# Performance work log

Hardware: AMD Instinct MI355X
Metric: run time of the kernel (lower is better)

## Reference

```python
"""Hybrid decoder trunk: DEPTH layers of a Griffin-style parallel-branch block.

Each layer: h = RMSNorm(x); one combined input projection of h whose columns are
partitioned into (conv v, conv B, conv C, conv SiLU-gate z, q, k, v, attn SiLU-gate z,
branch merge-gate logits). Branch A is an LFM2-style short gated convolution
B * conv3(C * v) (causal depthwise, width 3); branch B is sliding-window (128)
grouped-query attention with per-head learned sinks, QK-norm and no positional
encoding, computed over banded 128-position blocks. Each branch output is multiplied
by SiLU of its own gate path, projected to D_MODEL, the two are merged with
per-channel sigmoid gates computed from h, then one output projection and the
residual add.

Inputs: x (BATCH, SEQ, D_MODEL) float32 plus per-layer stacked parameters.
Output: (BATCH, SEQ, D_MODEL).
"""
import jax, jax.numpy as jnp
from jax import lax
import numpy as np

D_MODEL = 1024
BATCH = 4
SEQ = 4096
DEPTH = 4

CONV_WIDTH = D_MODEL
CONV_K = 3
N_Q_HEADS = 16
N_KV_HEADS = 4
HEAD_DIM = 64
ATTN_WIDTH = N_Q_HEADS * HEAD_DIM
KV_WIDTH = N_KV_HEADS * HEAD_DIM
WINDOW = 128
BLOCK = 128
N_BRANCHES = 2
EPS = 1e-6
NEG_INF = -1e30

IN_SIZES = (CONV_WIDTH, CONV_WIDTH, CONV_WIDTH, CONV_WIDTH,
            ATTN_WIDTH, KV_WIDTH, KV_WIDTH, ATTN_WIDTH,
            N_BRANCHES * D_MODEL)
IN_COLS = sum(IN_SIZES)
SPLIT_POINTS = tuple(int(c) for c in np.cumsum(IN_SIZES)[:-1])


def rms_norm(x, g):
    xf = x.astype(jnp.float32)
    y = xf * lax.rsqrt(jnp.mean(xf * xf, axis=-1, keepdims=True) + EPS)
    return (y * g.astype(jnp.float32)).astype(x.dtype)


def causal_depthwise_conv(u, w):
    s = u.shape[1]
    up = jnp.pad(u, ((0, 0), (CONV_K - 1, 0), (0, 0)))
    y = up[:, 0:s] * w[0]
    for k in range(1, CONV_K):
        y = y + up[:, k:k + s] * w[k]
    return y


def sliding_window_attention(q, k, v, sinks):
    b, s = q.shape[0], q.shape[1]
    nb = s // BLOCK
    g = N_Q_HEADS // N_KV_HEADS
    qb = q.reshape(b, nb, BLOCK, N_KV_HEADS, g, HEAD_DIM)

    def band(t):
        tb = t.reshape(b, nb, BLOCK, N_KV_HEADS, HEAD_DIM)
        prev = jnp.pad(tb[:, :-1], ((0, 0), (1, 0), (0, 0), (0, 0), (0, 0)))
        return jnp.concatenate([prev, tb], axis=2)

    kb, vb = band(k), band(v)
    scale = HEAD_DIM ** -0.5
    scores = jnp.einsum('bnqhgd,bnkhd->bnhgqk', qb.astype(jnp.float32),
                        kb.astype(jnp.float32)) * scale
    blk = jnp.arange(nb)[:, None, None]
    q_pos = blk * BLOCK + jnp.arange(BLOCK)[None, :, None]
    k_pos = (blk - 1) * BLOCK + jnp.arange(2 * BLOCK)[None, None, :]
    diff = q_pos - k_pos
    valid = (diff >= 0) & (diff < WINDOW) & (k_pos >= 0)
    scores = jnp.where(valid[None, :, None, None], scores, NEG_INF)
    sink = sinks.astype(jnp.float32).reshape(N_KV_HEADS, g)[None, None, :, :, None, None]
    m = jnp.maximum(jnp.max(scores, axis=-1, keepdims=True), sink)
    p = jnp.exp(scores - m)
    p = p / (jnp.sum(p, axis=-1, keepdims=True) + jnp.exp(sink - m))
    out = jnp.einsum('bnhgqk,bnkhd->bnqhgd', p.astype(v.dtype), vb)
    return out.reshape(b, s, ATTN_WIDTH)


def hybrid_layer(x, norm_g, w_in, conv_w, q_norm_g, k_norm_g, sinks,
                 w_conv_out, w_attn_out, gate_b, w_out):
    b, s, _ = x.shape
    h = rms_norm(x, norm_g)
    u = jnp.einsum('bsd,dc->bsc', h, w_in)
    v_c, b_c, c_c, z_c, q, k, v, z_a, gate_logits = jnp.split(u, SPLIT_POINTS, axis=-1)

    y_c = b_c * causal_depthwise_conv(c_c * v_c, conv_w)
    y_c = y_c * jax.nn.silu(z_c)
    y_a = jnp.einsum('bsc,cd->bsd', y_c, w_conv_out)

    q = rms_norm(q.reshape(b, s, N_Q_HEADS, HEAD_DIM), q_norm_g)
    k = rms_norm(k.reshape(b, s, N_KV_HEADS, HEAD_DIM), k_norm_g)
    v = v.reshape(b, s, N_KV_HEADS, HEAD_DIM)
    o = sliding_window_attention(q, k, v, sinks) * jax.nn.silu(z_a)
    y_b = jnp.einsum('bsc,cd->bsd', o, w_attn_out)

    gates = jax.nn.sigmoid(gate_logits + gate_b)
    g_a, g_b = jnp.split(gates, N_BRANCHES, axis=-1)
    merged = g_a * y_a + g_b * y_b
    return x + jnp.einsum('bsd,de->bse', merged, w_out)


def setup_inputs(seed: int = 0) -> dict:
    key = jax.random.key(seed)
    ks = jax.random.split(key, 12)
    f32 = jnp.float32
    x = jax.random.normal(ks[0], (BATCH, SEQ, D_MODEL), f32)
    norm_g = 1.0 + 0.05 * jax.random.normal(ks[1], (DEPTH, D_MODEL), f32)
    w_in = jax.random.normal(ks[2], (DEPTH, D_MODEL, IN_COLS), f32) * D_MODEL ** -0.5
    conv_w = jax.random.normal(ks[3], (DEPTH, CONV_K, CONV_WIDTH), f32) * CONV_K ** -0.5
    q_norm_g = 1.0 + 0.05 * jax.random.normal(ks[4], (DEPTH, HEAD_DIM), f32)
    k_norm_g = 1.0 + 0.05 * jax.random.normal(ks[5], (DEPTH, HEAD_DIM), f32)
    sinks = 0.5 * jax.random.normal(ks[6], (DEPTH, N_Q_HEADS), f32)
    w_conv_out = jax.random.normal(ks[7], (DEPTH, CONV_WIDTH, D_MODEL), f32) * CONV_WIDTH ** -0.5
    w_attn_out = jax.random.normal(ks[8], (DEPTH, ATTN_WIDTH, D_MODEL), f32) * ATTN_WIDTH ** -0.5
    gate_b = 0.02 * jax.random.normal(ks[9], (DEPTH, N_BRANCHES * D_MODEL), f32)
    w_out = jax.random.normal(ks[10], (DEPTH, D_MODEL, D_MODEL), f32) * D_MODEL ** -0.5
    return {"x": x, "norm_g": norm_g, "w_in": w_in, "conv_w": conv_w,
            "q_norm_g": q_norm_g, "k_norm_g": k_norm_g, "sinks": sinks,
            "w_conv_out": w_conv_out, "w_attn_out": w_attn_out,
            "gate_b": gate_b, "w_out": w_out}


def reference(x, norm_g, w_in, conv_w, q_norm_g, k_norm_g, sinks,
              w_conv_out, w_attn_out, gate_b, w_out):
    for l in range(DEPTH):
        x = hybrid_layer(x, norm_g[l], w_in[l], conv_w[l], q_norm_g[l], k_norm_g[l],
                         sinks[l], w_conv_out[l], w_attn_out[l], gate_b[l], w_out[l])
    return x
```

## Files before the change

kernel.hip:

```cpp
#include <hip/hip_runtime.h>
#include <hip/hip_cooperative_groups.h>
#include <cstdio>
#include <cstdint>
namespace cg = cooperative_groups;

#ifndef PROBE_DUP
#define PROBE_DUP 0
#endif
#ifndef MK_ONE_LAUNCH
#define MK_ONE_LAUNCH 1
#endif

#define LAS __attribute__((address_space(3)))
typedef unsigned short bf16_t;
typedef short bf16x8 __attribute__((ext_vector_type(8)));
typedef short s16x4 __attribute__((ext_vector_type(4)));
typedef float f32x4 __attribute__((ext_vector_type(4)));
typedef unsigned u32x4 __attribute__((ext_vector_type(4)));
typedef unsigned u32x2 __attribute__((ext_vector_type(2)));

constexpr int DM = 1024, BATCH = 4, SEQ = 4096, DEPTH = 4, M = BATCH * SEQ;
constexpr int NQH = 16, NKVH = 4, HD = 64, KVW = NKVH * HD;
constexpr int NCOLS = 4 * DM + DM + 2 * KVW + DM + 2 * DM;
constexpr float EPS = 1e-6f;
constexpr float LOG2E = 1.4426950408889634f;
constexpr float QSCALE = 0.125f * LOG2E;

constexpr size_t MiB = 1u << 20;
constexpr size_t WS_ROWSS = 0;
constexpr size_t WS_CTL = 512 * 1024, CTL_BYTES = 16384;
constexpr size_t WS_W = 1 * MiB;
constexpr size_t W_LAYER = 23 * MiB, W_CO = 17 * MiB, W_AO = 19 * MiB, W_OUT = 21 * MiB;
constexpr size_t WS_XB = 96 * MiB;
constexpr size_t WS_CV = 128 * MiB;
constexpr size_t WS_Q = 256 * MiB;
constexpr size_t WS_K = 288 * MiB;
constexpr size_t WS_V = 296 * MiB;
constexpr size_t WS_SZ = 304 * MiB;
constexpr size_t WS_G = 336 * MiB;
constexpr size_t WS_YC = 400 * MiB;
constexpr size_t WS_OA = 432 * MiB;
constexpr size_t WS_MG = 464 * MiB;
constexpr size_t WS_END = 496 * MiB;

constexpr int NWAVES = 8;
constexpr int LDS_BYTES = 147456;

typedef float f32x2_t __attribute__((ext_vector_type(2))); typedef __bf16 bf16x2_t __attribute__((ext_vector_type(2)));
__device__ __forceinline__ unsigned cvt_pk_bf16(float lo, float hi) { f32x2_t v = {lo, hi}; bf16x2_t b = __builtin_convertvector(v, bf16x2_t); return __builtin_bit_cast(unsigned, b); }
__device__ __forceinline__ float bf_lo(unsigned u) { return __uint_as_float(u << 16); }
__device__ __forceinline__ float bf_hi(unsigned u) { return __uint_as_float(u & 0xffff0000u); }
__device__ __forceinline__ float fast_sigmoid(float v) { return __builtin_amdgcn_rcpf(1.0f + __builtin_amdgcn_exp2f(-v * LOG2E)); }

namespace pg8 {
constexpr int BM = 256, BK = 64, HALF = 128, HTB = HALF * BK * 2, STAGE_BYTES = 8 * HTB, NXCD = 8, WGM = 8;
__host__ __device__ __forceinline__ int lds_byte(int r, int c) { const int st = (r >> 4) * 2 + (c >> 5), rr = r & 15, cc = c & 31, ob = rr * 64 + cc * 2; return st * 1024 + (ob ^ (((ob >> 9) & 1) << 5)); }
__host__ __device__ __forceinline__ void stage_rc(int b, int& R, int& C) { const int st = b / 1024, sb = b % 1024, swz = sb ^ (((sb >> 9) & 1) << 5); R = (st >> 1) * 16 + swz / 64; C = (st & 1) * 32 + (swz % 64) / 2; }
__host__ __device__ __forceinline__ int perm32(int rho) { const int n = rho >> 4, i = rho & 15; return 8 * (i >> 2) + 4 * n + (i & 3); }

struct Unit { int pm, pn, seg; };
struct Gemm { const bf16_t* A0; const bf16_t* B0; const bf16_t* A1; const bf16_t* B1; int K; };

struct StaticOrder {
    int nM, nN, nwg, G, c, nseg;
    __device__ void init(int M_, int N_, int G_, int c_, int nseg_) { nM = M_ / BM; nN = N_ / BM; nwg = nM * nN; G = G_; c = c_; nseg = nseg_; }
    __device__ bool next(int i, Unit& u) const {
        int ti = i; u.seg = 0;
        if (nseg == 2) { ti = i >> 1; u.seg = i & 1; }
        const long L = (long)ti * G + c; if (L >= nwg) return false;
        int wgid = (int)L; { const int q = nwg / NXCD, r = nwg % NXCD, xcd = wgid % NXCD, off = wgid / NXCD; wgid = (xcd < r ? xcd * (q + 1) : r * (q + 1) + (xcd - r) * q) + off; }
        const int nig = WGM * nN, gid = wgid / nig, fm = gid * WGM, gsz = (nM - fm) < WGM ? (nM - fm) : WGM;
        u.pm = fm + ((wgid % nig) % gsz); u.pn = (wgid % nig) / gsz; return true;
    }
};

typedef f32x4 Acc[2][2][4][2];

template <class Epi, bool ALIGN_EPI, bool SP2>
__device__ __forceinline__ void gemm_phase(LAS unsigned char* lds, const int tid, const Gemm g, const StaticOrder& S, const Epi& E) {
    const int wid = __builtin_amdgcn_readfirstlane(tid >> 6), lane = tid & 63, wr = wid >> 2, wc = wid & 3, fr = lane & 15, fq = lane >> 4;
    const int K = g.K, nt = K / BK;
    unsigned voffA[2], voffB[2];
#pragma unroll
    for (int i = 0; i < 2; ++i) { int R, C; stage_rc(tid * 16 + i * 8192, R, C); const int Rb = Epi::PERM ? ((R & ~31) + perm32(R & 31)) : R;
        voffA[i] = (unsigned)(R * K + C) * 2u; voffB[i] = (unsigned)(Rb * K + C) * 2u; }
    const size_t kstep = (size_t)(BK * 2);
    const size_t hstep = (size_t)HALF * K * 2;
    const size_t tstep = 2 * hstep;
    const unsigned ldsw = (unsigned)wid * 1024u;
    const int aoff = lds_byte(wr * 64 + fr, fq * 8), boff = lds_byte(wc * 32 + fr, fq * 8);
#define PG8_SA(b, h) (((b) * 2 + (h)) * HTB)
#define PG8_SB(b, h) ((4 + (b) * 2 + (h)) * HTB)
#define PG8_STAGE(bufoff, gbase, voff) do { _Pragma("unroll") for (int _i = 0; _i < 2; ++_i) \
        __builtin_amdgcn_global_load_lds((const unsigned*)((const char*)(gbase) + (voff)[_i]), (LAS unsigned*)(lds + (bufoff) + ldsw + _i * 8192), 16, 0, 0); } while (0)
#define PG8_LDA(dst, b, h) do { _Pragma("unroll") for (int m = 0; m < 4; ++m) _Pragma("unroll") for (int k = 0; k < 2; ++k) dst[m][k] = *(const LAS bf16x8*)(lds + PG8_SA(b, h) + aoff + m * 2048 + k * 1024); } while (0)
#define PG8_LDB(dst, b, h) do { _Pragma("unroll") for (int n = 0; n < 2; ++n) _Pragma("unroll") for (int k = 0; k < 2; ++k) dst[n][k] = *(const LAS bf16x8*)(lds + PG8_SB(b, h) + boff + n * 2048 + k * 1024); } while (0)
#define PG8_MMA(ai, bj, At, Bt) do { __builtin_amdgcn_s_setprio(1); _Pragma("unroll") for (int m = 0; m < 4; ++m) _Pragma("unroll") for (int n = 0; n < 2; ++n) _Pragma("unroll") for (int k = 0; k < 2; ++k) \
        acc[ai][bj][m][n] = __builtin_amdgcn_mfma_f32_16x16x32_bf16(Bt[n][k], At[m][k], acc[ai][bj][m][n], 0, 0, 0); __builtin_amdgcn_s_setprio(0); } while (0)
#define PG8_WAIT_V(n) asm volatile("s_waitcnt vmcnt(" #n ")" ::: "memory")
#define PG8_WAIT_L(n) asm volatile("s_waitcnt lgkmcnt(" #n ")" ::: "memory")
#define PG8_BAR __builtin_amdgcn_s_barrier()
#define PG8_SCHED __builtin_amdgcn_sched_barrier(0)
    Unit cur, nxt; int ui = 0;
    if (!S.next(0, cur)) return;
    Acc acc;
#pragma unroll
    for (int a = 0; a < 2; ++a)
#pragma unroll
        for (int b = 0; b < 2; ++b)
#pragma unroll
            for (int m = 0; m < 4; ++m)
#pragma unroll
                for (int n = 0; n < 2; ++n) acc[a][b][m][n] = (f32x4){0.f, 0.f, 0.f, 0.f};
    bf16x8 At[4][2], B0[2][2], B1[2][2];
    const char* cA = (const char*)(cur.seg ? g.A1 : g.A0) + (size_t)cur.pm * tstep; const char* cB = (const char*)(cur.seg ? g.B1 : g.B0) + (size_t)cur.pn * tstep;
    if constexpr (SP2) {
        PG8_STAGE(PG8_SB(0, 0), cB, voffB); PG8_STAGE(PG8_SB(0, 1), cB + hstep, voffB); PG8_STAGE(PG8_SA(0, 0), cA, voffA); PG8_STAGE(PG8_SA(0, 1), cA + hstep, voffA);
        if (wr == 1) PG8_BAR;
        PG8_WAIT_V(2); PG8_BAR;
        PG8_STAGE(PG8_SB(1, 0), cB + kstep, voffB); PG8_STAGE(PG8_SA(1, 0), cA + kstep, voffA); PG8_STAGE(PG8_SB(1, 1), cB + hstep + kstep, voffB);
        PG8_WAIT_V(6); PG8_BAR;
    } else {
        PG8_STAGE(PG8_SB(0, 0), cB, voffB); PG8_STAGE(PG8_SA(0, 0), cA, voffA); PG8_STAGE(PG8_SB(0, 1), cB + hstep, voffB); PG8_STAGE(PG8_SA(0, 1), cA + hstep, voffA);
        if (wr == 1) PG8_BAR;
        PG8_WAIT_V(4); PG8_BAR;
        PG8_STAGE(PG8_SB(1, 0), cB + kstep, voffB); PG8_STAGE(PG8_SA(1, 0), cA + kstep, voffA); PG8_STAGE(PG8_SB(1, 1), cB + hstep + kstep, voffB);
        PG8_WAIT_V(6); PG8_BAR;
    }
    for (;;) {
        const bool has_next = S.next(ui + 1, nxt);
        const char* nA = has_next ? (const char*)(nxt.seg ? g.A1 : g.A0) + (size_t)nxt.pm * tstep : cA; const char* nB = has_next ? (const char*)(nxt.seg ? g.B1 : g.B0) + (size_t)nxt.pn * tstep : cB;
        for (int t = 0; t < nt; t += 2) {
            const bool last = (t == nt - 2);
            const char* a1 = cA + (size_t)(t + 1) * kstep;
            const char* a2 = last ? nA : cA + (size_t)(t + 2) * kstep; const char* b2 = last ? nB : cB + (size_t)(t + 2) * kstep;
            const char* a3 = a2 + kstep; const char* b3 = b2 + kstep;
            if constexpr (SP2) {
            PG8_LDB(B0, 0, 0); PG8_LDB(B1, 0, 1); PG8_SCHED; PG8_LDA(At, 0, 0); PG8_STAGE(PG8_SA(1, 1), a1 + hstep, voffA);
            PG8_WAIT_V(8); PG8_WAIT_L(0); PG8_BAR; PG8_MMA(0, 0, At, B0); PG8_MMA(0, 1, At, B1); PG8_BAR; PG8_SCHED;
            PG8_LDA(At, 0, 1); PG8_STAGE(PG8_SB(0, 0), b2, voffB); PG8_STAGE(PG8_SB(0, 1), b2 + hstep, voffB); PG8_STAGE(PG8_SA(0, 0), a2, voffA);
            PG8_WAIT_V(8); PG8_WAIT_L(0); PG8_BAR; PG8_MMA(1, 0, At, B0); PG8_MMA(1, 1, At, B1); PG8_BAR; PG8_SCHED;
            PG8_LDB(B0, 1, 0); PG8_LDB(B1, 1, 1); PG8_SCHED; PG8_LDA(At, 1, 0); PG8_STAGE(PG8_SA(0, 1), a2 + hstep, voffA);
            PG8_WAIT_V(8); PG8_WAIT_L(0); PG8_BAR; PG8_MMA(0, 0, At, B0); PG8_MMA(0, 1, At, B1); PG8_BAR; PG8_SCHED;
            PG8_LDA(At, 1, 1); PG8_STAGE(PG8_SB(1, 0), b3, voffB); PG8_STAGE(PG8_SB(1, 1), b3 + hstep, voffB); PG8_STAGE(PG8_SA(1, 0), a3, voffA);
            PG8_WAIT_V(8); PG8_WAIT_L(0); PG8_BAR; PG8_MMA(1, 0, At, B0); PG8_MMA(1, 1, At, B1); PG8_BAR; PG8_SCHED;
            } else {
            PG8_LDB(B0, 0, 0); PG8_SCHED; PG8_LDA(At, 0, 0); PG8_STAGE(PG8_SA(1, 1), a1 + hstep, voffA);
            PG8_WAIT_L(8); PG8_BAR; PG8_WAIT_L(0); PG8_MMA(0, 0, At, B0); PG8_BAR; PG8_SCHED;
            PG8_LDB(B1, 0, 1); PG8_STAGE(PG8_SB(0, 0), b2, voffB);
            PG8_BAR; PG8_WAIT_L(0); PG8_MMA(0, 1, At, B1); PG8_BAR;
            PG8_LDA(At, 0, 1); PG8_STAGE(PG8_SA(0, 0), a2, voffA);
            PG8_BAR; PG8_WAIT_L(0); PG8_MMA(1, 0, At, B0); PG8_BAR; PG8_SCHED;
            PG8_STAGE(PG8_SB(0, 1), b2 + hstep, voffB);
            PG8_WAIT_V(6); PG8_BAR; PG8_MMA(1, 1, At, B1); PG8_BAR;
            PG8_LDB(B0, 1, 0); PG8_SCHED; PG8_LDA(At, 1, 0); PG8_STAGE(PG8_SA(0, 1), a2 + hstep, voffA);
            PG8_WAIT_L(8); PG8_BAR; PG8_WAIT_L(0); PG8_MMA(0, 0, At, B0); PG8_BAR; PG8_SCHED;
            PG8_LDB(B1, 1, 1); PG8_STAGE(PG8_SB(1, 0), b3, voffB);
            PG8_BAR; PG8_WAIT_L(0); PG8_MMA(0, 1, At, B1); PG8_BAR;
            PG8_LDA(At, 1, 1); PG8_STAGE(PG8_SA(1, 0), a3, voffA);
            PG8_BAR; PG8_WAIT_L(0); PG8_MMA(1, 0, At, B0); PG8_BAR; PG8_SCHED;
            PG8_STAGE(PG8_SB(1, 1), b3 + hstep, voffB);
            PG8_WAIT_V(6); PG8_BAR; PG8_MMA(1, 1, At, B1); PG8_BAR;
            }
        }
        if constexpr (ALIGN_EPI) { if (wr == 0) PG8_BAR; }
        bool keep = false;
        if constexpr (Epi::TWO_SEG) { if (cur.seg == 0) { E.mid(acc, cur, wr, wc, fr, fq); keep = true; } else E(acc, cur, wr, wc, fr, fq); }
        else E(acc, cur, wr, wc, fr, fq);
        if (!has_next) break;
        if (!keep) {
#pragma unroll
        for (int a = 0; a < 2; ++a)
#pragma unroll
            for (int b = 0; b < 2; ++b)
#pragma unroll
                for (int m = 0; m < 4; ++m)
#pragma unroll
                    for (int n = 0; n < 2; ++n) acc[a][b][m][n] = (f32x4){0.f, 0.f, 0.f, 0.f};
        }
        cur = nxt; cA = nA; cB = nB; ++ui;
        if constexpr (ALIGN_EPI) { if (wr == 1) PG8_BAR; }
    }
    PG8_WAIT_V(0);
    if constexpr (!ALIGN_EPI) { if (wr == 0) PG8_BAR; }
    PG8_BAR;
#undef PG8_SA
#undef PG8_SB
#undef PG8_STAGE
#undef PG8_LDA
#undef PG8_LDB
#undef PG8_MMA
#undef PG8_WAIT_V
#undef PG8_WAIT_L
#undef PG8_BAR
#undef PG8_SCHED
}
}

struct EpiIn {
    static constexpr bool PERM = true, TWO_SEG = false;
    bf16_t *CV, *Q, *Kb, *Vb, *SZ, *G; const float *rowss, *qg, *kg, *gate_b;
    __device__ __forceinline__ void store8(bf16_t* p, const f32x4& v0, const f32x4& v1) const {
        u32x4 w; w.x = cvt_pk_bf16(v0[0], v0[1]); w.y = cvt_pk_bf16(v0[2], v0[3]); w.z = cvt_pk_bf16(v1[0], v1[1]); w.w = cvt_pk_bf16(v1[2], v1[3]); *(u32x4*)p = w; }
    __device__ __forceinline__ void operator()(pg8::Acc& acc, const pg8::Unit& u, int wr, int wc, int fr, int fq) const {
        const int row0 = u.pm * 256 + wr * 64 + fr; const int pn = u.pn;
        float rs[2][4];
#pragma unroll
        for (int ai = 0; ai < 2; ++ai)
#pragma unroll
            for (int m = 0; m < 4; ++m) rs[ai][m] = 1.0f / sqrtf(rowss[row0 + ai * 128 + m * 16] * (1.0f / DM) + EPS);
        if (pn < 16 || pn == 21 || (pn >= 22 && pn < 26)) {
            bf16_t* base; int ld, colt; const bool act = (pn >= 22);
            if (pn < 16) { base = CV + (size_t)(pn >> 2) * ((size_t)M * DM); ld = DM; colt = (pn & 3) * 256; }
            else if (pn == 21) { base = Vb; ld = KVW; colt = 0; }
            else { base = SZ; ld = DM; colt = (pn - 22) * 256; }
            const int col0 = colt + wc * 32 + 8 * fq;
#pragma unroll
            for (int ai = 0; ai < 2; ++ai)
#pragma unroll
                for (int m = 0; m < 4; ++m) { bf16_t* rowp = base + (size_t)(row0 + ai * 128 + m * 16) * ld + col0; const float r = rs[ai][m];
#pragma unroll
                    for (int bj = 0; bj < 2; ++bj) { f32x4 v0 = acc[ai][bj][m][0] * r, v1 = acc[ai][bj][m][1] * r;
                        if (act) {
#pragma unroll
                            for (int i = 0; i < 4; ++i) { v0[i] = v0[i] * fast_sigmoid(v0[i]); v1[i] = v1[i] * fast_sigmoid(v1[i]); } }
                        store8(rowp + bj * 128, v0, v1); } }
        } else if (pn >= 26) {
            const int colt = (pn - 26) * 256, col0 = colt + wc * 32 + 8 * fq;
            f32x4 bv[2][2];
#pragma unroll
            for (int bj = 0; bj < 2; ++bj)
#pragma unroll
                for (int n = 0; n < 2; ++n) bv[bj][n] = *(const f32x4*)(gate_b + col0 + bj * 128 + 4 * n);
#pragma unroll
            for (int ai = 0; ai < 2; ++ai)
#pragma unroll
                for (int m = 0; m < 4; ++m) { bf16_t* rowp = G + (size_t)(row0 + ai * 128 + m * 16) * (2 * DM) + col0; const float r = rs[ai][m];
#pragma unroll
                    for (int bj = 0; bj < 2; ++bj) { f32x4 v0 = acc[ai][bj][m][0] * r + bv[bj][0], v1 = acc[ai][bj][m][1] * r + bv[bj][1];
#pragma unroll
                        for (int i = 0; i < 4; ++i) { v0[i] = fast_sigmoid(v0[i]); v1[i] = fast_sigmoid(v1[i]); }
                        store8(rowp + bj * 128, v0, v1); } }
        } else {
            const bool isq = pn < 20; bf16_t* base = isq ? Q : Kb; const int ld = isq ? DM : KVW, colt = isq ? (pn - 16) * 256 : 0;
            const float* gp = isq ? qg : kg; const float sc = isq ? QSCALE : 1.0f;
            f32x4 gv[2][2];
#pragma unroll
            for (int bj = 0; bj < 2; ++bj)
#pragma unroll
                for (int n = 0; n < 2; ++n) gv[bj][n] = *(const f32x4*)(gp + 32 * bj + 8 * fq + 4 * n) * sc;
            const int col0 = colt + wc * 64 + 8 * fq;
#pragma unroll
            for (int ai = 0; ai < 2; ++ai)
#pragma unroll
                for (int m = 0; m < 4; ++m) { bf16_t* rowp = base + (size_t)(row0 + ai * 128 + m * 16) * ld + col0; const float r = rs[ai][m];
                    f32x4 v[2][2]; float ss = 0.f;
#pragma unroll
                    for (int bj = 0; bj < 2; ++bj)
#pragma unroll
                        for (int n = 0; n < 2; ++n) { v[bj][n] = acc[ai][bj][m][n] * r; ss += (v[bj][n][0] * v[bj][n][0] + v[bj][n][1] * v[bj][n][1]) + (v[bj][n][2] * v[bj][n][2] + v[bj][n][3] * v[bj][n][3]); }
                    ss += __shfl_xor(ss, 16); ss += __shfl_xor(ss, 32);
                    const float rq = 1.0f / sqrtf(ss * (1.0f / HD) + EPS);
#pragma unroll
                    for (int bj = 0; bj < 2; ++bj) store8(rowp + bj * 32, v[bj][0] * rq * gv[bj][0], v[bj][1] * rq * gv[bj][1]); }
        }
    }
};

struct EpiMerge {
    static constexpr bool PERM = true, TWO_SEG = true;
    const bf16_t* G; bf16_t* MG;
    __device__ __forceinline__ void mid(pg8::Acc& acc, const pg8::Unit& u, int wr, int wc, int fr, int fq) const {
        const int row0 = u.pm * 256 + wr * 64 + fr, col0 = u.pn * 256 + wc * 32 + 8 * fq;
#pragma unroll
        for (int ai = 0; ai < 2; ++ai)
#pragma unroll
            for (int m = 0; m < 4; ++m) { const bf16_t* gp = G + (size_t)(row0 + ai * 128 + m * 16) * (2 * DM) + col0;
#pragma unroll
                for (int bj = 0; bj < 2; ++bj) { const u32x4 a = *(const u32x4*)(gp + bj * 128), b = *(const u32x4*)(gp + DM + bj * 128);
#pragma unroll
                    for (int j = 0; j < 4; ++j) { const float r0 = bf_lo(a[j]) * __builtin_amdgcn_rcpf(fmaxf(bf_lo(b[j]), 1e-30f)), r1 = bf_hi(a[j]) * __builtin_amdgcn_rcpf(fmaxf(bf_hi(b[j]), 1e-30f));
                        acc[ai][bj][m][j >> 1][(j & 1) * 2] *= r0; acc[ai][bj][m][j >> 1][(j & 1) * 2 + 1] *= r1; } } }
    }
    __device__ __forceinline__ void operator()(pg8::Acc& acc, const pg8::Unit& u, int wr, int wc, int fr, int fq) const {
        const int row0 = u.pm * 256 + wr * 64 + fr, col0 = u.pn * 256 + wc * 32 + 8 * fq;
#pragma unroll
        for (int ai = 0; ai < 2; ++ai)
#pragma unroll
            for (int m = 0; m < 4; ++m) { const size_t ro = (size_t)(row0 + ai * 128 + m * 16); const bf16_t* gp = G + ro * (2 * DM) + DM + col0; bf16_t* op = MG + ro * DM + col0;
#pragma unroll
                for (int bj = 0; bj < 2; ++bj) { const u32x4 b = *(const u32x4*)(gp + bj * 128); u32x4 w;
#pragma unroll
                    for (int j = 0; j < 4; ++j) w[j] = cvt_pk_bf16(acc[ai][bj][m][j >> 1][(j & 1) * 2] * bf_lo(b[j]), acc[ai][bj][m][j >> 1][(j & 1) * 2 + 1] * bf_hi(b[j]));
                    *(u32x4*)(op + bj * 128) = w; } }
    }
};

struct EpiOut {
    static constexpr bool PERM = false, TWO_SEG = false;
    const float* xin; float* xout; bf16_t* XB; float* rowss_next;
    __device__ __forceinline__ void operator()(pg8::Acc& acc, const pg8::Unit& u, int wr, int wc, int fr, int fq) const {
        const int row0 = u.pm * 256 + wr * 64 + fr, col0 = u.pn * 256 + wc * 32 + 4 * fq;
#pragma unroll
        for (int ai = 0; ai < 2; ++ai)
#pragma unroll
            for (int m = 0; m < 4; ++m) { const size_t off = (size_t)(row0 + ai * 128 + m * 16) * DM + col0; float ss = 0.f;
#pragma unroll
                for (int bj = 0; bj < 2; ++bj)
#pragma unroll
                    for (int n = 0; n < 2; ++n) { const f32x4 xv = *(const f32x4*)(xin + off + bj * 128 + n * 16); const f32x4 o = xv + acc[ai][bj][m][n];
                        *(f32x4*)(xout + off + bj * 128 + n * 16) = o; ss += (o[0] * o[0] + o[1] * o[1]) + (o[2] * o[2] + o[3] * o[3]);
                        if (rowss_next) { u32x2 w; w.x = cvt_pk_bf16(o[0], o[1]); w.y = cvt_pk_bf16(o[2], o[3]); *(u32x2*)(XB + off + bj * 128 + n * 16) = w; } }
                if (rowss_next) { ss += __shfl_xor(ss, 16); ss += __shfl_xor(ss, 32); if (fq == 0) atomicAdd(rowss_next + row0 + ai * 128 + m * 16, ss); } }
    }
};

struct Frame {
    LAS unsigned char* lds; int tid, lane, wave, vcu, G, bx;
    const float *x, *norm_g, *w_in, *conv_w, *qng, *kng, *sinks, *w_co, *w_ao, *gate_b, *w_out; float* out; unsigned char* ws;
};
__device__ __forceinline__ float wave_sum(float v) {
#pragma unroll
    for (int o = 1; o < 64; o <<= 1) v += __shfl_xor(v, o);
    return v;
}
__device__ __forceinline__ void p0_transpose_item(const float* W, int K, int N, bf16_t* WT, const float* gk, int plo, int phi, LAS float* scr, int item, int lane) {
    const int nblk = N / 32, kb = item / nblk, nb = item % nblk, k0 = 64 * kb, n0 = 32 * nb;
#pragma unroll 8
    for (int i = 0; i < 32; ++i) { const int kk = 2 * i + (lane >> 5); float w = W[(size_t)(k0 + kk) * N + n0 + (lane & 31)]; if (gk) w *= gk[k0 + kk]; scr[kk * 33 + (lane & 31)] = w; }
    asm volatile("s_waitcnt lgkmcnt(0)" ::: "memory");
    int d0 = n0;
    if (n0 >= plo && n0 < phi) { const int t = n0 & 255, wc_ = t >> 6, bj_ = (t >> 5) & 1; d0 = (n0 & ~255) + 128 * bj_ + 32 * wc_; }
    const int c = lane & 7;
#pragma unroll
    for (int j = 0; j < 4; ++j) { const int n = (lane >> 3) + 8 * j; const LAS float* s = scr + (8 * c) * 33 + n;
        u32x4 o; o.x = cvt_pk_bf16(s[0 * 33], s[1 * 33]); o.y = cvt_pk_bf16(s[2 * 33], s[3 * 33]); o.z = cvt_pk_bf16(s[4 * 33], s[5 * 33]); o.w = cvt_pk_bf16(s[6 * 33], s[7 * 33]);
        *(u32x4*)(WT + (size_t)(d0 + n) * K + k0 + 8 * c) = o; }
    asm volatile("s_waitcnt lgkmcnt(0)" ::: "memory");
}
__device__ __forceinline__ void p0_prologue(Frame& F) {
    LAS float* scr = (LAS float*)(F.lds + F.wave * 16384);
    const int gw = F.vcu * NWAVES + F.wave, NGW = F.G * NWAVES;
    constexpr int I_IN = (DM / 64) * (NCOLS / 32), I_SQ = (DM / 64) * (DM / 32), I_L = I_IN + 3 * I_SQ;
    for (int it = gw; it < DEPTH * I_L; it += NGW) {
        const int l = it / I_L; int r = it - l * I_L;
        unsigned char* wl = F.ws + WS_W + (size_t)l * W_LAYER;
        if (r < I_IN) { p0_transpose_item(F.w_in + (size_t)l * DM * NCOLS, DM, NCOLS, (bf16_t*)wl, F.norm_g + l * DM, 4 * DM, 4 * DM + DM + KVW, scr, r, F.lane); continue; } r -= I_IN;
        if (r < I_SQ) { p0_transpose_item(F.w_co + (size_t)l * DM * DM, DM, DM, (bf16_t*)(wl + W_CO), nullptr, 0, 0, scr, r, F.lane); continue; } r -= I_SQ;
        if (r < I_SQ) { p0_transpose_item(F.w_ao + (size_t)l * DM * DM, DM, DM, (bf16_t*)(wl + W_AO), nullptr, 0, 0, scr, r, F.lane); continue; } r -= I_SQ;
        p0_transpose_item(F.w_out + (size_t)l * DM * DM, DM, DM, (bf16_t*)(wl + W_OUT), nullptr, 0, 0, scr, r, F.lane);
    }
    float* rowss = (float*)(F.ws + WS_ROWSS); bf16_t* XB = (bf16_t*)(F.ws + WS_XB);
    for (int m = gw; m < M; m += NGW) {
        const f32x4* xr = (const f32x4*)(F.x + (size_t)m * DM) + F.lane; f32x4 v[4]; float s = 0.f;
#pragma unroll
        for (int j = 0; j < 4; ++j) { v[j] = xr[64 * j]; s += (v[j].x * v[j].x + v[j].y * v[j].y) + (v[j].z * v[j].z + v[j].w * v[j].w); }
        s = wave_sum(s);
        u32x2* o8 = (u32x2*)(XB + (size_t)m * DM) + F.lane;
#pragma unroll
        for (int j = 0; j < 4; ++j) { u32x2 w; w.x = cvt_pk_bf16(v[j].x, v[j].y); w.y = cvt_pk_bf16(v[j].z, v[j].w); o8[64 * j] = w; }
        if (F.lane == 0) rowss[m] = s;
        if (F.lane >= 1 && F.lane < DEPTH) rowss[(size_t)F.lane * M + m] = 0.f;
    }
}

__device__ __forceinline__ void conv_phase(Frame& F, int l) {
    const bf16_t* CVv = (const bf16_t*)(F.ws + WS_CV); const bf16_t* CVb = CVv + (size_t)M * DM; const bf16_t* CVc = CVb + (size_t)M * DM; const bf16_t* CVz = CVc + (size_t)M * DM;
    bf16_t* YC = (bf16_t*)(F.ws + WS_YC);
    const int cg8 = F.tid & 127, sub = F.tid >> 7;
    const float* cw = F.conv_w + (size_t)l * 3 * DM + cg8 * 8;
    float w0[8], w1[8], w2[8];
#pragma unroll
    for (int j = 0; j < 8; ++j) { w0[j] = cw[j]; w1[j] = cw[DM + j]; w2[j] = cw[2 * DM + j]; }
    for (int it = F.vcu; it < M / 64; it += F.G) {
        const int t0 = it * 64 + sub * 16; const size_t o0 = (size_t)t0 * DM + cg8 * 8;
        float p2[8], p1[8];
        if ((t0 & (SEQ - 1)) == 0) {
#pragma unroll
            for (int j = 0; j < 8; ++j) { p2[j] = 0.f; p1[j] = 0.f; }
        } else {
            const u32x4 va = *(const u32x4*)(CVv + o0 - 2 * DM), ca = *(const u32x4*)(CVc + o0 - 2 * DM), vb = *(const u32x4*)(CVv + o0 - DM), cb = *(const u32x4*)(CVc + o0 - DM);
#pragma unroll
            for (int j = 0; j < 4; ++j) { p2[2 * j] = bf_lo(va[j]) * bf_lo(ca[j]); p2[2 * j + 1] = bf_hi(va[j]) * bf_hi(ca[j]); p1[2 * j] = bf_lo(vb[j]) * bf_lo(cb[j]); p1[2 * j + 1] = bf_hi(vb[j]) * bf_hi(cb[j]); }
        }
#pragma unroll 4
        for (int t = 0; t < 16; ++t) {
            const size_t o = o0 + (size_t)t * DM;
            const u32x4 vv = *(const u32x4*)(CVv + o), cc = *(const u32x4*)(CVc + o), bb = *(const u32x4*)(CVb + o), zz = *(const u32x4*)(CVz + o);
            float y[8];
#pragma unroll
            for (int j = 0; j < 4; ++j) {
                const float c0 = bf_lo(vv[j]) * bf_lo(cc[j]), c1 = bf_hi(vv[j]) * bf_hi(cc[j]);
                const float z0 = bf_lo(zz[j]), z1 = bf_hi(zz[j]);
                y[2 * j] = bf_lo(bb[j]) * (w0[2 * j] * p2[2 * j] + w1[2 * j] * p1[2 * j] + w2[2 * j] * c0) * (z0 * fast_sigmoid(z0));
                y[2 * j + 1] = bf_hi(bb[j]) * (w0[2 * j + 1] * p2[2 * j + 1] + w1[2 * j + 1] * p1[2 * j + 1] + w2[2 * j + 1] * c1) * (z1 * fast_sigmoid(z1));
                p2[2 * j] = p1[2 * j]; p2[2 * j + 1] = p1[2 * j + 1]; p1[2 * j] = c0; p1[2 * j + 1] = c1;
            }
            u32x4 w; w.x = cvt_pk_bf16(y[0], y[1]); w.y = cvt_pk_bf16(y[2], y[3]); w.z = cvt_pk_bf16(y[4], y[5]); w.w = cvt_pk_bf16(y[6], y[7]);
            *(u32x4*)(YC + o) = w;
        }
    }
}

constexpr int KV_STRIDE = 160, KV_ROWS = 384, KV_IMG = KV_ROWS * KV_STRIDE;
__device__ __forceinline__ void attn_issue(const bf16_t* Qg, const bf16_t* SZ, const float* sinks, long qrow0, int hk, int it, int fq, bf16x8 (&q)[2], u32x2 (&sz)[4], float& sk) {
    const int rg = it >> 2, h = hk * 4 + (it & 3);
    const size_t ro = (size_t)(qrow0 + 128 * rg) * DM + h * HD;
    q[0] = *(const bf16x8*)(Qg + ro + 8 * fq); q[1] = *(const bf16x8*)(Qg + ro + 32 + 8 * fq);
#pragma unroll
    for (int dt = 0; dt < 4; ++dt) sz[dt] = *(const u32x2*)(SZ + ro + 16 * dt + 4 * fq);
    sk = sinks[h];
}
__device__ __forceinline__ void attn_phase(Frame& F, int l) {
    const bf16_t* Qg = (const bf16_t*)(F.ws + WS_Q); const bf16_t* Kg = (const bf16_t*)(F.ws + WS_K); const bf16_t* Vg = (const bf16_t*)(F.ws + WS_V);
    const bf16_t* SZ = (const bf16_t*)(F.ws + WS_SZ); bf16_t* OA = (bf16_t*)(F.ws + WS_OA);
    const float* sinks = F.sinks + l * NQH;
    LAS unsigned char* Kl = F.lds; LAS unsigned char* Vl = F.lds + KV_IMG;
    const int lane = F.lane, w = F.wave, fr = lane & 15, fq = lane >> 4;
    constexpr int NDU = BATCH * NKVH * (SEQ / 256);
    const float NEG = -INFINITY;
    for (int du = F.vcu; du < NDU; du += F.G) {
        const int n2 = du & 15, hk = (du >> 4) & 3, b = du >> 6;
        const long seq0 = (long)b * SEQ; const int band0 = 256 * n2 - 128;
        u32x4 kreg[6], vreg[6];
#pragma unroll
        for (int i = 0; i < 6; ++i) {
            const int idx = F.tid + 512 * i, r = idx >> 3, ch = idx & 7; int t = band0 + r; t = t < 0 ? 0 : t;
            const size_t go = (size_t)(seq0 + t) * KVW + hk * HD + ch * 8; kreg[i] = *(const u32x4*)(Kg + go); vreg[i] = *(const u32x4*)(Vg + go);
        }
        const long qrow0 = seq0 + 256 * n2 + 16 * w + fr;
        bf16x8 qc[2], qn[2]; u32x2 szc[4], szn[4]; float skc, skn;
        attn_issue(Qg, SZ, sinks, qrow0, hk, 0, fq, qn, szn, skn);
#pragma unroll
        for (int i = 0; i < 6; ++i) {
            const int idx = F.tid + 512 * i, r = idx >> 3, ch = idx & 7;
            *(LAS u32x4*)(Kl + r * KV_STRIDE + ch * 16) = kreg[i]; *(LAS u32x4*)(Vl + r * KV_STRIDE + ch * 16) = vreg[i];
        }
        __syncthreads();
        const int t9 = (w + 9 > 15 ? 15 : w + 9) - w;
#pragma unroll 1
        for (int it = 0; it < 8; ++it) {
            const int rg = it >> 2, h = hk * 4 + (it & 3);
            qc[0] = qn[0]; qc[1] = qn[1]; skc = skn;
#pragma unroll
            for (int dt = 0; dt < 4; ++dt) szc[dt] = szn[dt];
            attn_issue(Qg, SZ, sinks, qrow0, hk, it < 7 ? it + 1 : 7, fq, qn, szn, skn);
            const LAS unsigned char* kbase = Kl + (128 * rg + 16 * w + fr) * KV_STRIDE + 16 * fq;
            const LAS unsigned char* vbase = Vl + (128 * rg + 16 * w + 4 * fq + (fr >> 2)) * KV_STRIDE + 8 * (fr & 3);
            const float sink2 = skc * LOG2E;
            f32x4 st[9];
#pragma unroll
            for (int j = 0; j < 9; ++j) {
                const bf16x8 k0 = *(const LAS bf16x8*)(kbase + j * 16 * KV_STRIDE), k1 = *(const LAS bf16x8*)(kbase + j * 16 * KV_STRIDE + 64);
                f32x4 a = __builtin_amdgcn_mfma_f32_16x16x32_bf16(k0, qc[0], (f32x4){0.f, 0.f, 0.f, 0.f}, 0, 0, 0);
                st[j] = __builtin_amdgcn_mfma_f32_16x16x32_bf16(k1, qc[1], a, 0, 0, 0);
            }
#pragma unroll
            for (int i = 0; i < 4; ++i) { const int kk = 4 * fq + i; if (!(kk > fr)) st[0][i] = NEG; if (kk > fr) st[8][i] = NEG; }
            if (n2 == 0 && rg == 0) {
#pragma unroll
                for (int j = 0; j < 8; ++j) if (w + j < 8) st[j] = (f32x4){NEG, NEG, NEG, NEG};
            }
            float mx = sink2;
#pragma unroll
            for (int j = 0; j < 9; ++j) mx = fmaxf(mx, fmaxf(fmaxf(st[j][0], st[j][1]), fmaxf(st[j][2], st[j][3])));
            mx = fmaxf(mx, __shfl_xor(mx, 16)); mx = fmaxf(mx, __shfl_xor(mx, 32));
            float sum = 0.f;
#pragma unroll
            for (int j = 0; j < 9; ++j)
#pragma unroll
                for (int i = 0; i < 4; ++i) { st[j][i] = __builtin_amdgcn_exp2f(st[j][i] - mx); sum += st[j][i]; }
            sum += __shfl_xor(sum, 16); sum += __shfl_xor(sum, 32);
            const float inv = __builtin_amdgcn_rcpf(sum + __builtin_amdgcn_exp2f(sink2 - mx));
            f32x4 ot[4];
#pragma unroll
            for (int dt = 0; dt < 4; ++dt) ot[dt] = (f32x4){0.f, 0.f, 0.f, 0.f};
#pragma unroll
            for (int s5 = 0; s5 < 5; ++s5) {
                u32x4 pw;
                pw.x = cvt_pk_bf16(st[2 * s5][0], st[2 * s5][1]); pw.y = cvt_pk_bf16(st[2 * s5][2], st[2 * s5][3]);
                if (s5 < 4) { pw.z = cvt_pk_bf16(st[2 * s5 + 1][0], st[2 * s5 + 1][1]); pw.w = cvt_pk_bf16(st[2 * s5 + 1][2], st[2 * s5 + 1][3]); } else { pw.z = 0u; pw.w = 0u; }
                const bf16x8 pf = __builtin_bit_cast(bf16x8, pw);
                const int off0 = (2 * s5) * 16 * KV_STRIDE, off1 = (s5 < 4 ? (2 * s5 + 1) : t9) * 16 * KV_STRIDE;
#pragma unroll
                for (int dt = 0; dt < 4; ++dt) {
                    const s16x4 lo = __builtin_bit_cast(s16x4, __builtin_amdgcn_ds_read_tr16_b64_v4i16((LAS s16x4*)(vbase + off0 + 32 * dt)));
                    const s16x4 hi = __builtin_bit_cast(s16x4, __builtin_amdgcn_ds_read_tr16_b64_v4i16((LAS s16x4*)(vbase + off1 + 32 * dt)));
                    const bf16x8 vf = (bf16x8){lo[0], lo[1], lo[2], lo[3], hi[0], hi[1], hi[2], hi[3]};
                    ot[dt] = __builtin_amdgcn_mfma_f32_16x16x32_bf16(vf, pf, ot[dt], 0, 0, 0);
                }
            }
            bf16_t* op = OA + (size_t)(qrow0 + 128 * rg) * DM + h * HD + 4 * fq;
#pragma unroll
            for (int dt = 0; dt < 4; ++dt) {
                u32x2 o; o.x = cvt_pk_bf16(ot[dt][0] * inv * bf_lo(szc[dt].x), ot[dt][1] * inv * bf_hi(szc[dt].x)); o.y = cvt_pk_bf16(ot[dt][2] * inv * bf_lo(szc[dt].y), ot[dt][3] * inv * bf_hi(szc[dt].y));
                *(u32x2*)(op + 16 * dt) = o;
            }
        }
        __syncthreads();
    }
}

#define XB_TMO      128
#define XB_XCNT(j)  (256  + 64 * (j))
#define XB_XSUB(j)  (1280 + 64 * (j))
#define XB_XGEN(j)  (2304 + 64 * (j))
#define XB_TOP      3328
#define XB_TOPGEN   3392
#define XCD_BAR_WORDS 3456
#define XB_SPIN_CAP (1u << 18)
__device__ __forceinline__ unsigned xb_ld(unsigned* p)              { return __hip_atomic_load(p, __ATOMIC_RELAXED, __HIP_MEMORY_SCOPE_AGENT); }
__device__ __forceinline__ unsigned xb_add(unsigned* p, unsigned v) { return __hip_atomic_fetch_add(p, v, __ATOMIC_RELAXED, __HIP_MEMORY_SCOPE_AGENT); }
__device__ __forceinline__ unsigned xb_xcc_id() { return (unsigned)__builtin_amdgcn_s_getreg((3 << 11) | 20) & 0xFu; }
#define XB_SPIN(cond, bar) do { unsigned _sp = 0; while (cond) { __builtin_amdgcn_s_sleep(1); \
    if ((++_sp & 255u) == 0u) { if (xb_ld(&(bar)[XB_TMO])) break; if (_sp > XB_SPIN_CAP) { atomicAdd(&(bar)[XB_TMO], 1u); break; } } } } while (0)
struct XcdBarrier { unsigned* bar; unsigned x; volatile LAS unsigned* st; };
__device__ __forceinline__ XcdBarrier xcd_barrier_post(unsigned* bar, volatile LAS unsigned* st) {
    XcdBarrier b; b.bar = bar; b.x = xb_xcc_id(); b.st = st;
    if (threadIdx.x == 0) (void)xb_add(&bar[XB_XCNT(b.x)], 1u);
    return b;
}
__device__ __forceinline__ void xcd_barrier_complete(unsigned* bar, unsigned x, unsigned& nloc, unsigned& nx) {
    const unsigned G = gridDim.x * gridDim.y * gridDim.z;
    unsigned sum, cnt, mine, sp = 0u;
    for (;;) {
        sum = 0u; cnt = 0u; mine = 0u;
#pragma unroll
        for (unsigned j = 0; j < 16; ++j) { const unsigned c = xb_ld(&bar[XB_XCNT(j)]); sum += c; cnt += (c > 0u) ? 1u : 0u; mine = (j == x) ? c : mine; }
        if (sum == G) break;
        __builtin_amdgcn_s_sleep(1);
        if ((++sp & 255u) == 0u) { if (xb_ld(&bar[XB_TMO])) break; if (sp > XB_SPIN_CAP) { atomicAdd(&bar[XB_TMO], 1u); break; } }
    }
    nloc = mine > 0u ? mine : 1u; nx = cnt > 0u ? cnt : 1u;
}
__device__ __forceinline__ void xcd_barrier(const XcdBarrier& b) {
    asm volatile("s_waitcnt vmcnt(0)" ::: "memory");
    __syncthreads();
    if (threadIdx.x == 0) {
        unsigned* bar = b.bar;
        __builtin_amdgcn_s_waitcnt(0);
        unsigned nloc = b.st[0], nx = b.st[1];
        if (nloc == 0u) { xcd_barrier_complete(bar, b.x, nloc, nx); b.st[0] = nloc; b.st[1] = nx; }
        const unsigned old = xb_add(&bar[XB_XSUB(b.x)], 1u);
        const unsigned gen = old / nloc;
        if (old + 1u == (gen + 1u) * nloc) {
            __builtin_amdgcn_fence(__ATOMIC_RELEASE, "agent");
            asm volatile("s_waitcnt vmcnt(0)" ::: "memory");
            const unsigned og = xb_add(&bar[XB_TOP], 1u);
            const unsigned tg = og / nx;
            if (og + 1u == (tg + 1u) * nx) xb_add(&bar[XB_TOPGEN], 1u);
            else XB_SPIN(xb_ld(&bar[XB_TOPGEN]) == tg, bar);
            __builtin_amdgcn_fence(__ATOMIC_ACQUIRE, "agent");
            xb_add(&bar[XB_XGEN(b.x)], 1u);
            asm volatile("s_waitcnt vmcnt(0)" ::: "memory");
        } else {
            XB_SPIN(xb_ld(&bar[XB_XGEN(b.x)]) == gen, bar);
            __builtin_amdgcn_fence(__ATOMIC_ACQUIRE, "agent");
            asm volatile("s_waitcnt vmcnt(0)" ::: "memory");
        }
    }
    __syncthreads();
}

struct Args { const float* in[11]; float* out; unsigned char* ws; int ph_lo, ph_hi; };
constexpr int NPHASES = 1 + 4 * DEPTH;

__global__ void __launch_bounds__(NWAVES * 64, 2) fwd_kernel(Args args) {
    extern __shared__ __attribute__((aligned(16))) unsigned char lds_raw[];
    const int lo = args.ph_lo, hi = args.ph_hi;
    volatile LAS unsigned* MISC = (volatile LAS unsigned*)((LAS unsigned char*)lds_raw + 131072 + 320);
    if (threadIdx.x < 32) MISC[threadIdx.x] = 0u;
    __syncthreads();
    XcdBarrier bar = xcd_barrier_post((unsigned*)(args.ws + WS_CTL), MISC + 8);
    for (int ph = lo; ph < hi; ++ph) {
        if (ph > lo) { if (ph == 1) cg::this_grid().sync(); else xcd_barrier(bar); }
        Frame F;
        F.lds = (LAS unsigned char*)lds_raw;
        { int t = threadIdx.x; asm volatile("" : "+v"(t)); F.tid = t; }
        F.lane = F.tid & 63; F.wave = __builtin_amdgcn_readfirstlane(F.tid >> 6);
        { int gsz = gridDim.x, bx = blockIdx.x; asm volatile("" : "+s"(gsz), "+s"(bx)); F.G = gsz; F.bx = bx; F.vcu = (F.G % 8 == 0) ? (bx % 8) * (F.G / 8) + bx / 8 : bx; }
        F.x = args.in[0]; F.norm_g = args.in[1]; F.w_in = args.in[2]; F.conv_w = args.in[3]; F.qng = args.in[4]; F.kng = args.in[5]; F.sinks = args.in[6];
        F.w_co = args.in[7]; F.w_ao = args.in[8]; F.gate_b = args.in[9]; F.w_out = args.in[10]; F.out = args.out;
        size_t wz = 0; asm volatile("" : "+s"(wz)); unsigned char* ws = args.ws + wz; F.ws = ws;
        float* rowss = (float*)(ws + WS_ROWSS);
        bf16_t* XB = (bf16_t*)(ws + WS_XB);
        if (ph == 0) { p0_prologue(F); if (PROBE_DUP & 1) p0_prologue(F); continue; }
        const int l = (ph - 1) >> 2, s = (ph - 1) & 3;
        unsigned char* wl = ws + WS_W + (size_t)l * W_LAYER;
        if (s == 0) {
            pg8::Gemm g{XB, (const bf16_t*)wl, XB, (const bf16_t*)wl, DM};
            pg8::StaticOrder S; S.init(M, NCOLS, F.G, F.bx, 1);
            EpiIn E{(bf16_t*)(ws + WS_CV), (bf16_t*)(ws + WS_Q), (bf16_t*)(ws + WS_K), (bf16_t*)(ws + WS_V), (bf16_t*)(ws + WS_SZ), (bf16_t*)(ws + WS_G),
                    rowss + (size_t)l * M, F.qng + l * HD, F.kng + l * HD, F.gate_b + l * 2 * DM};
            pg8::gemm_phase<EpiIn, true, true>(F.lds, F.tid, g, S, E);
            if (PROBE_DUP & 2) pg8::gemm_phase<EpiIn, true, true>(F.lds, F.tid, g, S, E);
        } else if (s == 1) {
            attn_phase(F, l); if (PROBE_DUP & 4) attn_phase(F, l);
            conv_phase(F, l); if (PROBE_DUP & 8) conv_phase(F, l);
        } else if (s == 2) {
            pg8::Gemm g{(const bf16_t*)(ws + WS_YC), (const bf16_t*)(wl + W_CO), (const bf16_t*)(ws + WS_OA), (const bf16_t*)(wl + W_AO), DM};
            pg8::StaticOrder S; S.init(M, DM, F.G, F.bx, 2);
            EpiMerge E{(const bf16_t*)(ws + WS_G), (bf16_t*)(ws + WS_MG)};
            pg8::gemm_phase<EpiMerge, true, true>(F.lds, F.tid, g, S, E);
            if (PROBE_DUP & 16) pg8::gemm_phase<EpiMerge, true, true>(F.lds, F.tid, g, S, E);
        } else {
            pg8::Gemm g{(const bf16_t*)(ws + WS_MG), (const bf16_t*)(wl + W_OUT), (const bf16_t*)(ws + WS_MG), (const bf16_t*)(wl + W_OUT), DM};
            pg8::StaticOrder S; S.init(M, DM, F.G, F.bx, 1);
            const bool lastl = (l == DEPTH - 1);
            EpiOut E{l == 0 ? F.x : F.out, F.out, XB, lastl ? nullptr : rowss + (size_t)(l + 1) * M};
            if (PROBE_DUP & 32) { EpiOut E2{l == 0 ? F.x : F.out, (float*)(ws + WS_CV), XB, nullptr}; pg8::gemm_phase<EpiOut, true, true>(F.lds, F.tid, g, S, E2); }
            pg8::gemm_phase<EpiOut, true, true>(F.lds, F.tid, g, S, E);
        }
    }
}

extern "C" void kernel_launch(void* const* d_in, const int* in_sizes, int n_in, void* d_out, int out_size, void* d_ws, size_t ws_size, hipStream_t stream) {
    static int grid = 0;
    if (grid == 0) {
        if (n_in != 11 || in_sizes[0] != M * DM || out_size != M * DM || ws_size < WS_END) {
            fprintf(stderr, "kernel_launch: unexpected shapes: n_in %d in0 %d out %d ws %zu (need %zu)\n", n_in, n_in > 0 ? in_sizes[0] : -1, out_size, ws_size, (size_t)WS_END); grid = -1; return; }
        int dev = 0, cus = 0, per_cu = 0;
        hipGetDevice(&dev); hipDeviceGetAttribute(&cus, hipDeviceAttributeMultiprocessorCount, dev);
        if (hipFuncSetAttribute((const void*)fwd_kernel, hipFuncAttributeMaxDynamicSharedMemorySize, LDS_BYTES) != hipSuccess) { fprintf(stderr, "kernel_launch: hipFuncSetAttribute failed\n"); grid = -1; return; }
        if (hipOccupancyMaxActiveBlocksPerMultiprocessor(&per_cu, (const void*)fwd_kernel, NWAVES * 64, LDS_BYTES) != hipSuccess || per_cu < 1) { fprintf(stderr, "kernel_launch: occupancy query says %d\n", per_cu); per_cu = 1; }
        (void)hipGetLastError();
        grid = cus * 1;
        fprintf(stderr, "kernel_launch: grid %d (cus %d, per_cu %d)\n", grid, cus, per_cu);
    }
    if (grid < 0) return;
    Args a{};
    for (int i = 0; i < 11; ++i) a.in[i] = (const float*)d_in[i];
    a.out = (float*)d_out; a.ws = (unsigned char*)d_ws;
    if (hipMemsetAsync((char*)d_ws + WS_CTL, 0, CTL_BYTES, stream) != hipSuccess) { fprintf(stderr, "kernel_launch: memset failed\n"); return; }
#if MK_ONE_LAUNCH
    a.ph_lo = 0; a.ph_hi = NPHASES;
    void* kargs[] = {&a};
    hipError_t e = hipLaunchCooperativeKernel((const void*)fwd_kernel, dim3(grid), dim3(NWAVES * 64), kargs, LDS_BYTES, stream);
    if (e != hipSuccess) fprintf(stderr, "kernel_launch: cooperative launch failed: %s (grid %d)\n", hipGetErrorString(e), grid);
#else
    for (int p = 0; p < NPHASES; ++p) { a.ph_lo = p; a.ph_hi = p + 1; hipLaunchKernelGGL(fwd_kernel, dim3(grid), dim3(NWAVES * 64), LDS_BYTES, stream, a); }
#endif
}
```

Baseline: 2.193 ms.

## Defer per-layer weight conversion into idle GEMM tail blocks and widen transpose tiles

Only layer 0's weights are converted to bf16 during the prologue. Each later layer's conversion runs after the input-projection GEMM of the previous layer, on the blocks left idle by the GEMM's tail wave, so the work fills otherwise wasted time. The transpose item grows to 64x64 tiles with float4 global loads and a padded 65-wide LDS scratch. The barrier choice also changes: the grid-wide sync is used only when hi > NPHASES, which is outside the normal phase range. This risks a correctness hazard if the idle-block conversion ordering or the LDS scratch size interacts badly with other phases.

```diff
diff --git a/kernel.hip b/kernel.hip
--- a/kernel.hip
+++ b/kernel.hip
@@ -324,32 +324,45 @@
     for (int o = 1; o < 64; o <<= 1) v += __shfl_xor(v, o);
     return v;
 }
-__device__ __forceinline__ void p0_transpose_item(const float* W, int K, int N, bf16_t* WT, const float* gk, int plo, int phi, LAS float* scr, int item, int lane) {
-    const int nblk = N / 32, kb = item / nblk, nb = item % nblk, k0 = 64 * kb, n0 = 32 * nb;
-#pragma unroll 8
-    for (int i = 0; i < 32; ++i) { const int kk = 2 * i + (lane >> 5); float w = W[(size_t)(k0 + kk) * N + n0 + (lane & 31)]; if (gk) w *= gk[k0 + kk]; scr[kk * 33 + (lane & 31)] = w; }
+constexpr int P0_SCR = 64 * 65 * 4;
+__device__ __forceinline__ void p0_item64(const float* W, int K, int N, bf16_t* WT, const float* gk, int plo, int phi, LAS float* scr, int item, int lane) {
+    const int nblk = N / 64, kb = item / nblk, nb = item - kb * nblk, k0 = 64 * kb, n0 = 64 * nb;
+    const int lr = lane >> 4, lc = lane & 15;
+    f32x4 v[16];
+#pragma unroll
+    for (int i = 0; i < 16; ++i) v[i] = *(const f32x4*)(W + (size_t)(k0 + 4 * i + lr) * N + n0 + 4 * lc);
+    if (gk) {
+#pragma unroll
+        for (int i = 0; i < 16; ++i) v[i] = v[i] * gk[k0 + 4 * i + lr];
+    }
+#pragma unroll
+    for (int i = 0; i < 16; ++i) { LAS float* d = scr + (4 * i + lr) * 65 + 4 * lc; d[0] = v[i][0]; d[1] = v[i][1]; d[2] = v[i][2]; d[3] = v[i][3]; }
     asm volatile("s_waitcnt lgkmcnt(0)" ::: "memory");
-    int d0 = n0;
-    if (n0 >= plo && n0 < phi) { const int t = n0 & 255, wc_ = t >> 6, bj_ = (t >> 5) & 1; d0 = (n0 & ~255) + 128 * bj_ + 32 * wc_; }
+    const bool perm = (n0 >= plo && n0 < phi); const int wc_ = (n0 & 255) >> 6;
     const int c = lane & 7;
 #pragma unroll
-    for (int j = 0; j < 4; ++j) { const int n = (lane >> 3) + 8 * j; const LAS float* s = scr + (8 * c) * 33 + n;
-        u32x4 o; o.x = cvt_pk_bf16(s[0 * 33], s[1 * 33]); o.y = cvt_pk_bf16(s[2 * 33], s[3 * 33]); o.z = cvt_pk_bf16(s[4 * 33], s[5 * 33]); o.w = cvt_pk_bf16(s[6 * 33], s[7 * 33]);
-        *(u32x4*)(WT + (size_t)(d0 + n) * K + k0 + 8 * c) = o; }
+    for (int j = 0; j < 8; ++j) { const int n = (lane >> 3) + 8 * j; const LAS float* sp = scr + (8 * c) * 65 + n;
+        u32x4 o; o.x = cvt_pk_bf16(sp[0 * 65], sp[1 * 65]); o.y = cvt_pk_bf16(sp[2 * 65], sp[3 * 65]); o.z = cvt_pk_bf16(sp[4 * 65], sp[5 * 65]); o.w = cvt_pk_bf16(sp[6 * 65], sp[7 * 65]);
+        const int drow = perm ? (n0 & ~255) + 128 * (n >> 5) + 32 * wc_ + (n & 31) : n0 + n;
+        *(u32x4*)(WT + (size_t)drow * K + k0 + 8 * c) = o; }
     asm volatile("s_waitcnt lgkmcnt(0)" ::: "memory");
 }
+__device__ __forceinline__ void convert_layer(Frame& F, int l, int icu, int ncu) {
+    LAS float* scr = (LAS float*)(F.lds + F.wave * P0_SCR);
+    const int gw = icu * NWAVES + F.wave, NGW = ncu * NWAVES;
+    constexpr int I_IN = (DM / 64) * (NCOLS / 64), I_SQ = (DM / 64) * (DM / 64), I_L = I_IN + 3 * I_SQ;
+    unsigned char* wl = F.ws + WS_W + (size_t)l * W_LAYER;
+    for (int it = gw; it < I_L; it += NGW) {
+        int r = it;
+        if (r < I_IN) { p0_item64(F.w_in + (size_t)l * DM * NCOLS, DM, NCOLS, (bf16_t*)wl, F.norm_g + l * DM, 4 * DM, 4 * DM + DM + KVW, scr, r, F.lane); continue; } r -= I_IN;
+        if (r < I_SQ) { p0_item64(F.w_co + (size_t)l * DM * DM, DM, DM, (bf16_t*)(wl + W_CO), nullptr, 0, 0, scr, r, F.lane); continue; } r -= I_SQ;
+        if (r < I_SQ) { p0_item64(F.w_ao + (size_t)l * DM * DM, DM, DM, (bf16_t*)(wl + W_AO), nullptr, 0, 0, scr, r, F.lane); continue; } r -= I_SQ;
+        p0_item64(F.w_out + (size_t)l * DM * DM, DM, DM, (bf16_t*)(wl + W_OUT), nullptr, 0, 0, scr, r, F.lane);
+    }
+}
 __device__ __forceinline__ void p0_prologue(Frame& F) {
-    LAS float* scr = (LAS float*)(F.lds + F.wave * 16384);
+    convert_layer(F, 0, F.vcu, F.G);
     const int gw = F.vcu * NWAVES + F.wave, NGW = F.G * NWAVES;
-    constexpr int I_IN = (DM / 64) * (NCOLS / 32), I_SQ = (DM / 64) * (DM / 32), I_L = I_IN + 3 * I_SQ;
-    for (int it = gw; it < DEPTH * I_L; it += NGW) {
-        const int l = it / I_L; int r = it - l * I_L;
-        unsigned char* wl = F.ws + WS_W + (size_t)l * W_LAYER;
-        if (r < I_IN) { p0_transpose_item(F.w_in + (size_t)l * DM * NCOLS, DM, NCOLS, (bf16_t*)wl, F.norm_g + l * DM, 4 * DM, 4 * DM + DM + KVW, scr, r, F.lane); continue; } r -= I_IN;
-        if (r < I_SQ) { p0_transpose_item(F.w_co + (size_t)l * DM * DM, DM, DM, (bf16_t*)(wl + W_CO), nullptr, 0, 0, scr, r, F.lane); continue; } r -= I_SQ;
-        if (r < I_SQ) { p0_transpose_item(F.w_ao + (size_t)l * DM * DM, DM, DM, (bf16_t*)(wl + W_AO), nullptr, 0, 0, scr, r, F.lane); continue; } r -= I_SQ;
-        p0_transpose_item(F.w_out + (size_t)l * DM * DM, DM, DM, (bf16_t*)(wl + W_OUT), nullptr, 0, 0, scr, r, F.lane);
-    }
     float* rowss = (float*)(F.ws + WS_ROWSS); bf16_t* XB = (bf16_t*)(F.ws + WS_XB);
     for (int m = gw; m < M; m += NGW) {
         const f32x4* xr = (const f32x4*)(F.x + (size_t)m * DM) + F.lane; f32x4 v[4]; float s = 0.f;
@@ -568,12 +581,12 @@
 __global__ void __launch_bounds__(NWAVES * 64, 2) fwd_kernel(Args args) {
     extern __shared__ __attribute__((aligned(16))) unsigned char lds_raw[];
     const int lo = args.ph_lo, hi = args.ph_hi;
-    volatile LAS unsigned* MISC = (volatile LAS unsigned*)((LAS unsigned char*)lds_raw + 131072 + 320);
+    volatile LAS unsigned* MISC = (volatile LAS unsigned*)((LAS unsigned char*)lds_raw + LDS_BYTES - 128);
     if (threadIdx.x < 32) MISC[threadIdx.x] = 0u;
     __syncthreads();
     XcdBarrier bar = xcd_barrier_post((unsigned*)(args.ws + WS_CTL), MISC + 8);
     for (int ph = lo; ph < hi; ++ph) {
-        if (ph > lo) { if (ph == 1) cg::this_grid().sync(); else xcd_barrier(bar); }
+        if (ph > lo) { if (hi > NPHASES) cg::this_grid().sync(); else xcd_barrier(bar); }
         Frame F;
         F.lds = (LAS unsigned char*)lds_raw;
         { int t = threadIdx.x; asm volatile("" : "+v"(t)); F.tid = t; }
@@ -594,6 +607,7 @@
                     rowss + (size_t)l * M, F.qng + l * HD, F.kng + l * HD, F.gate_b + l * 2 * DM};
             pg8::gemm_phase<EpiIn, true, true>(F.lds, F.tid, g, S, E);
             if (PROBE_DUP & 2) pg8::gemm_phase<EpiIn, true, true>(F.lds, F.tid, g, S, E);
+            { const int rem = S.nwg % F.G; if (l + 1 < DEPTH && rem != 0 && F.bx >= rem) convert_layer(F, l + 1, F.bx - rem, F.G - rem); else if (l + 1 < DEPTH && rem == 0) convert_layer(F, l + 1, F.vcu, F.G); }
         } else if (s == 1) {
             attn_phase(F, l); if (PROBE_DUP & 4) attn_phase(F, l);
             conv_phase(F, l); if (PROBE_DUP & 8) conv_phase(F, l);
```

Result: faster. 2.010 ms (-8.3%).
